# Kernel optimization log

Hardware: AMD Instinct MI355X
Metric: run time of the kernel (lower is better)

## Reference

```python
"""One layer of a chunk-causal hybrid streaming-encoder trunk (Griffin-style gated parallel merge).

Inputs:
  x : (BATCH, SEQ, D_MODEL) float32 residual stream
  p : (DEPTH, BATCH, SEQ, PLE_DIM) float32 per-layer input embeddings
  learned parameters stacked over DEPTH (see setup_inputs)
Output:
  (BATCH, SEQ, D_MODEL) float32

Per layer:
  u = RMSNorm(h); z = u @ W_in (single combined projection, columns partitioned into
  SWA q/k/v, FoX q/k/v, FoX forget-gate logits, two per-channel branch gates)
  branch A: sliding-window GQA (window 128 = 2 chunks, block-causal chunk mask) with ALiBi
            and learned per-head attention sinks, computed in banded 128-query blocks
  branch B: forgetting attention (FoX): logits + cumsum(log f) decay bias, per-frame causal,
            swept over 128-query blocks
  each branch projected to D_MODEL, merged by sigmoid gates, one output projection, residual add
  squared-ReLU MLP (pre-RMSNorm), residual add
  per-layer embedding: h += sigmoid(RMSNorm(h) @ W_g) * (p[i] @ W_p)
Final RMSNorm.
"""
import jax, jax.numpy as jnp
from jax import lax
import numpy as np

D_MODEL = 1024
BATCH = 2
SEQ = 8192
DEPTH = 1

CHUNK = 64
PLE_DIM = 256
HEAD_DIM = 64
SWA_HEADS = 8
SWA_KV_HEADS = 2
SWA_GROUP = SWA_HEADS // SWA_KV_HEADS
WINDOW = 128
SWA_BLOCK = WINDOW
FOX_HEADS = 8
FOX_BLOCK = 128
D_FF = 4 * D_MODEL
N_BRANCH = 2
RMS_EPS = 1e-6

SWA_Q = SWA_HEADS * HEAD_DIM
SWA_KV = SWA_KV_HEADS * HEAD_DIM
FOX_W = FOX_HEADS * HEAD_DIM
GATE_W = N_BRANCH * D_MODEL
SPLIT_POINTS = tuple(np.cumsum([SWA_Q, SWA_KV, SWA_KV, FOX_W, FOX_W, FOX_W, FOX_HEADS]).tolist())
D_IN = SPLIT_POINTS[-1] + GATE_W


def alibi_slopes(n_heads):
    return jnp.asarray(np.array([2.0 ** (-8.0 * (h + 1) / n_heads) for h in range(n_heads)], dtype=np.float32))


def rms_norm(x, g):
    x32 = x.astype(jnp.float32)
    y = x32 * lax.rsqrt(jnp.mean(jnp.square(x32), axis=-1, keepdims=True) + RMS_EPS)
    return (y * g.astype(jnp.float32)).astype(x.dtype)


def sliding_window_attention(q, k, v, sinks):
    """q: (B,S,SWA_HEADS,hd); k,v: (B,S,SWA_KV_HEADS,hd); sinks: (SWA_HEADS,). Returns (B,S,SWA_Q)."""
    B, S = q.shape[0], q.shape[1]
    nb = S // SWA_BLOCK
    SB = SWA_BLOCK
    qb = q.reshape(B, nb, SB, SWA_KV_HEADS, SWA_GROUP, HEAD_DIM)
    kb = k.reshape(B, nb, SB, SWA_KV_HEADS, HEAD_DIM)
    vb = v.reshape(B, nb, SB, SWA_KV_HEADS, HEAD_DIM)

    def band(t):
        prev = jnp.pad(t[:, :-1], ((0, 0), (1, 0), (0, 0), (0, 0), (0, 0)))
        return jnp.concatenate([prev, t], axis=2)

    k_band, v_band = band(kb), band(vb)
    s = jnp.einsum('bnqkgd,bnskd->bnkgqs', qb, k_band).astype(jnp.float32) * (HEAD_DIM ** -0.5)

    qi = jnp.arange(SB)[:, None] + SB
    si = jnp.arange(2 * SB)[None, :]
    chunk_diff = qi // CHUNK - si // CHUNK
    band_ok = (chunk_diff >= 0) & (chunk_diff <= WINDOW // CHUNK)
    real_key = (jnp.arange(nb)[:, None, None] > 0) | (si >= SB)[None]
    mask = band_ok[None] & real_key

    slopes = alibi_slopes(SWA_HEADS).reshape(SWA_KV_HEADS, SWA_GROUP)
    alibi = -slopes[:, :, None, None] * jnp.abs(qi - si).astype(jnp.float32)
    s = jnp.where(mask[None, :, None, None], s + alibi[None, None], -jnp.inf)

    sink = jnp.broadcast_to(sinks.astype(jnp.float32).reshape(SWA_KV_HEADS, SWA_GROUP)[None, None, :, :, None, None],
                            s.shape[:-1] + (1,))
    probs = jax.nn.softmax(jnp.concatenate([s, sink], axis=-1), axis=-1)[..., :-1]
    out = jnp.einsum('bnkgqs,bnskd->bnqkgd', probs.astype(v.dtype), v_band)
    return out.reshape(B, S, SWA_Q)


def forgetting_attention(q, k, v, f_logit):
    """FoX: q,k,v (B,S,FOX_HEADS,hd); f_logit (B,S,FOX_HEADS). Per-frame causal. Returns (B,S,FOX_W)."""
    B, S = q.shape[0], q.shape[1]
    nb = S // FOX_BLOCK
    log_f = jax.nn.log_sigmoid(f_logit.astype(jnp.float32))
    c = jnp.cumsum(log_f, axis=1)
    c_k = c.transpose(0, 2, 1)
    kh = k.transpose(0, 2, 1, 3)
    vh = v.transpose(0, 2, 1, 3)
    q_blocks = q.reshape(B, nb, FOX_BLOCK, FOX_HEADS, HEAD_DIM).transpose(1, 0, 3, 2, 4)
    c_blocks = c.reshape(B, nb, FOX_BLOCK, FOX_HEADS).transpose(1, 0, 3, 2)
    k_pos = jnp.arange(S)
    scale = HEAD_DIM ** -0.5

    def one_block(args):
        qb, cq, n = args
        s = jnp.einsum('bhqd,bhsd->bhqs', qb, kh).astype(jnp.float32) * scale
        s = s + cq[..., None] - c_k[:, :, None, :]
        q_pos = n * FOX_BLOCK + jnp.arange(FOX_BLOCK)
        s = jnp.where((k_pos[None, :] <= q_pos[:, None])[None, None], s, -jnp.inf)
        probs = jax.nn.softmax(s, axis=-1)
        return jnp.einsum('bhqs,bhsd->bhqd', probs.astype(vh.dtype), vh)

    out = lax.map(one_block, (q_blocks, c_blocks, jnp.arange(nb, dtype=jnp.int32)))
    return out.transpose(1, 0, 3, 2, 4).reshape(B, S, FOX_W)


def setup_inputs(seed: int = 0) -> dict:
    key = jax.random.key(seed)
    ks = jax.random.split(key, 18)

    def dense(k, fan_in, fan_out):
        return jax.random.normal(k, (DEPTH, fan_in, fan_out), jnp.float32) * fan_in ** -0.5

    def gain(k, shape):
        return 1.0 + 0.02 * jax.random.normal(k, shape, jnp.float32)

    return {
        "x": jax.random.normal(ks[0], (BATCH, SEQ, D_MODEL), jnp.float32),
        "p": jax.random.normal(ks[1], (DEPTH, BATCH, SEQ, PLE_DIM), jnp.float32),
        "g_mix": gain(ks[2], (DEPTH, D_MODEL)),
        "w_in": dense(ks[3], D_MODEL, D_IN),
        "b_forget": 3.0 + 0.5 * jax.random.normal(ks[4], (DEPTH, FOX_HEADS), jnp.float32),
        "swa_sinks": 0.5 * jax.random.normal(ks[5], (DEPTH, SWA_HEADS), jnp.float32),
        "w_br_swa": dense(ks[6], SWA_Q, D_MODEL),
        "w_br_fox": dense(ks[7], FOX_W, D_MODEL),
        "w_mix_out": dense(ks[8], D_MODEL, D_MODEL),
        "g_mlp": gain(ks[9], (DEPTH, D_MODEL)),
        "w_ff1": dense(ks[10], D_MODEL, D_FF),
        "w_ff2": dense(ks[11], D_FF, D_MODEL),
        "g_ple": gain(ks[12], (DEPTH, D_MODEL)),
        "w_ple_gate": dense(ks[13], D_MODEL, D_MODEL),
        "w_ple_proj": dense(ks[14], PLE_DIM, D_MODEL),
        "g_final": gain(ks[15], (D_MODEL,)),
    }


def reference(x, p, g_mix, w_in, b_forget, swa_sinks, w_br_swa, w_br_fox, w_mix_out,
              g_mlp, w_ff1, w_ff2, g_ple, w_ple_gate, w_ple_proj, g_final):
    B, S = x.shape[0], x.shape[1]
    h = x
    for i in range(DEPTH):
        u = rms_norm(h, g_mix[i])
        z = u @ w_in[i]
        q_a, k_a, v_a, q_b, k_b, v_b, f_b, gate_logits = jnp.split(z, SPLIT_POINTS, axis=-1)
        y_a = sliding_window_attention(
            q_a.reshape(B, S, SWA_HEADS, HEAD_DIM),
            k_a.reshape(B, S, SWA_KV_HEADS, HEAD_DIM),
            v_a.reshape(B, S, SWA_KV_HEADS, HEAD_DIM),
            swa_sinks[i]) @ w_br_swa[i]
        y_b = forgetting_attention(
            q_b.reshape(B, S, FOX_HEADS, HEAD_DIM),
            k_b.reshape(B, S, FOX_HEADS, HEAD_DIM),
            v_b.reshape(B, S, FOX_HEADS, HEAD_DIM),
            f_b + b_forget[i]) @ w_br_fox[i]
        gates = jax.nn.sigmoid(gate_logits).reshape(B, S, N_BRANCH, D_MODEL)
        mixed = gates[:, :, 0] * y_a + gates[:, :, 1] * y_b
        h = h + mixed @ w_mix_out[i]
        u = rms_norm(h, g_mlp[i])
        h = h + jnp.square(jax.nn.relu(u @ w_ff1[i])) @ w_ff2[i]
        ple_gate = jax.nn.sigmoid(rms_norm(h, g_ple[i]) @ w_ple_gate[i])
        h = h + ple_gate * (p[i] @ w_ple_proj[i])
    return rms_norm(h, g_final)
```

## Files before the change

kernel.hip:

```cpp
#include <hip/hip_runtime.h>
#include <hip/hip_cooperative_groups.h>
#include <cstdio>
#include <cstdint>
__device__ __forceinline__ int fresh_lane() { int l; asm volatile("v_mbcnt_lo_u32_b32 %0, -1, 0\n\tv_mbcnt_hi_u32_b32 %0, -1, %0" : "=v"(l)); return l; }

namespace pg8 {

#define PG8_LAS __attribute__((address_space(3)))
typedef unsigned short bf16_t;
typedef short bf16x8 __attribute__((ext_vector_type(8)));
typedef float f32x4 __attribute__((ext_vector_type(4)));
typedef unsigned u32x4 __attribute__((ext_vector_type(4)));
constexpr int BM = 256, BK = 64, HALF = 128, HTB = HALF * BK * 2  , STAGE_BYTES = 8 * HTB, NXCD = 8, WGM = 8;

__host__ __device__ __forceinline__ int lds_byte(int r, int c) { const int st = (r >> 4) * 2 + (c >> 5), rr = r & 15, cc = c & 31, ob = rr * 64 + cc * 2; return st * 1024 + (ob ^ (((ob >> 9) & 1) << 5)); }
__host__ __device__ __forceinline__ void stage_rc(int b, int& R, int& C) { const int st = b / 1024, sb = b % 1024, swz = sb ^ (((sb >> 9) & 1) << 5); R = (st >> 1) * 16 + swz / 64; C = (st & 1) * 32 + (swz % 64) / 2; }
__host__ __device__ __forceinline__ int perm32(int rho) { const int n = rho >> 4, i = rho & 15; return 8 * (i >> 2) + 4 * n + (i & 3); }

struct Unit { int pm, pn; };
struct Gemm { const bf16_t* A; const bf16_t* Bt; int M, N, K, lda; };

struct StaticOrder {
    int nM, nN, nwg, G, c;
    __host__ __device__ void init(int M, int N, int G_, int c_) { nM = M / BM; nN = N / BM; nwg = nM * nN; G = G_; c = c_; }
    __host__ __device__ bool next(int i, Unit& u) const {
        const long L = (long)i * G + c; if (L >= nwg) return false;
        int wgid = (int)L; { const int q = nwg / NXCD, r = nwg % NXCD, xcd = wgid % NXCD, off = wgid / NXCD; wgid = (xcd < r ? xcd * (q + 1) : r * (q + 1) + (xcd - r) * q) + off; }
        const int nig = WGM * nN, gid = wgid / nig, fm = gid * WGM, gsz = (nM - fm) < WGM ? (nM - fm) : WGM;
        u.pm = fm + ((wgid % nig) % gsz); u.pn = (wgid % nig) / gsz; return true;
    }
    __device__ __forceinline__ void a_ready(const Unit&) const {}
    __device__ __forceinline__ void done(const Unit&) const {}
};

__device__ __forceinline__ unsigned cvt_pk_bf16(float lo, float hi) { unsigned r; asm volatile("v_cvt_pk_bf16_f32 %0, %1, %2" : "=v"(r) : "v"(lo), "v"(hi)); return r; }
typedef float f32x2 __attribute__((ext_vector_type(2)));
struct OneUnit { int pm, pn; __device__ bool next(int i, Unit& u) const { if (i) return false; u.pm = pm; u.pn = pn; return true; } __device__ __forceinline__ void a_ready(const Unit&) const {} __device__ __forceinline__ void done(const Unit&) const {} };
constexpr int ZP = 4352;
constexpr float C2F = 0.125f * 1.4426950408889634f;
__device__ __forceinline__ float sigmoidf_fast(float x) { return __builtin_amdgcn_rcpf(1.0f + __builtin_amdgcn_exp2f(-1.4426950408889634f * x)); }
__device__ __forceinline__ f32x4 bf4_lo(unsigned a, unsigned b) { return (f32x4){__uint_as_float(a << 16), __uint_as_float(a & 0xffff0000u), __uint_as_float(b << 16), __uint_as_float(b & 0xffff0000u)}; }
__device__ __forceinline__ u32x4 pack8(f32x4 v0, f32x4 v1) { u32x4 w; w.x = cvt_pk_bf16(v0[0], v0[1]); w.y = cvt_pk_bf16(v0[2], v0[3]); w.z = cvt_pk_bf16(v1[0], v1[1]); w.w = cvt_pk_bf16(v1[2], v1[3]); return w; }
__device__ __forceinline__ float rstd_from_stats(const float* st, int row) { const f32x4* s = (const f32x4*)(st + (size_t)row * 16); const f32x4 a = s[0], b = s[1], c = s[2], d = s[3];
    const float t = ((a[0] + a[1]) + (a[2] + a[3])) + ((b[0] + b[1]) + (b[2] + b[3])) + ((c[0] + c[1]) + (c[2] + c[3])) + ((d[0] + d[1]) + (d[2] + d[3])); return 1.0f / sqrtf(t * (1.0f / 1024.0f) + 1e-6f); }
#define EPI_ROWS(...) _Pragma("unroll") for (int ai = 0; ai < 2; ++ai) _Pragma("unroll") for (int m = 0; m < 4; ++m) { const int row = u.pm * BM + ai * HALF + wr * 64 + m * 16 + fr; __VA_ARGS__ asm volatile("" ::: "memory"); }
#define EPI_COLS(...) _Pragma("unroll") for (int bj = 0; bj < 2; ++bj) { const int col = u.pn * BM + bj * HALF + wc * 32 + 8 * fq; const f32x4 a0 = acc[ai][bj][m][0], a1 = acc[ai][bj][m][1]; __VA_ARGS__ }
struct EpiZ { static constexpr bool PERM = true, AFTER_DRAIN = false; bf16_t* Z; unsigned* NM; int pn_off;
    __device__ __forceinline__ void operator()(const f32x4 (&acc)[2][2][4][2], const Unit& u, int wr, int wc, int fr, int fq) const {
        const int pn = u.pn + pn_off; const int mode = (pn >= 9) ? 2 : ((pn == 0 || pn == 1 || pn == 3 || pn == 4) ? 1 : 0);
        const bool nrm = (pn >= 3 && pn <= 6); float mx0 = 0.f, mx1 = 0.f;
        EPI_ROWS( bf16_t* rowp = Z + (size_t)row * ZP; EPI_COLS( f32x4 v0 = a0, v1 = a1;
            if (mode == 1) { v0 = v0 * C2F; v1 = v1 * C2F; }
            else if (mode == 2) { _Pragma("unroll") for (int e = 0; e < 4; ++e) { v0[e] = sigmoidf_fast(v0[e]); v1[e] = sigmoidf_fast(v1[e]); } }
            if (nrm) { float ss = ((v0[0] * v0[0] + v0[1] * v0[1]) + (v0[2] * v0[2] + v0[3] * v0[3])) + ((v1[0] * v1[0] + v1[1] * v1[1]) + (v1[2] * v1[2] + v1[3] * v1[3]));
                ss += __shfl_xor(ss, 16); ss += __shfl_xor(ss, 32); if (bj == 0) mx0 = fmaxf(mx0, ss); else mx1 = fmaxf(mx1, ss); }
            *(u32x4*)(rowp + col + pn_off * BM) = pack8(v0, v1); ) )
        if (nrm) {
#pragma unroll
            for (int o = 1; o < 16; o <<= 1) { mx0 = fmaxf(mx0, __shfl_xor(mx0, o)); mx1 = fmaxf(mx1, __shfl_xor(mx1, o)); }
            if (fr == 0 && fq == 0) {
                const int isk = (pn >= 5), cr = (pn - (isk ? 5 : 3)) * 4 + (wc >> 1), half = wc & 1;
                unsigned* b0 = isk ? NM + 1024 + ((u.pm >> 5) * 8 + cr) * 2 + half : NM + (u.pm * 8 + cr) * 2 + half;
                atomicMax(b0, __float_as_uint(mx0 * 1.0001f)); atomicMax(b0 + 4, __float_as_uint(mx1 * 1.0001f));
            } }
    } };
#define EPI_GROUP(NR, ...) _Pragma("unroll") for (int ai = 0; ai < 2; ++ai) _Pragma("unroll") for (int mg = 0; mg < 4; mg += NR) { __VA_ARGS__ asm volatile("" ::: "memory"); }
#define EPI_ROWOF(mm) (u.pm * BM + ai * HALF + wr * 64 + (mm) * 16 + fr)
#define EPI_COLOF(bj) (u.pn * BM + (bj) * HALF + wc * 32 + 8 * fq)
struct EpiT1 { static constexpr bool PERM = true, AFTER_DRAIN = false; const bf16_t* G; bf16_t* T;
    __device__ __forceinline__ void operator()(const f32x4 (&acc)[2][2][4][2], const Unit& u, int wr, int wc, int fr, int fq) const {
        EPI_GROUP(4, u32x4 g[4][2];
            _Pragma("unroll") for (int i = 0; i < 4; ++i) _Pragma("unroll") for (int bj = 0; bj < 2; ++bj) g[i][bj] = *(const u32x4*)(G + (size_t)EPI_ROWOF(mg + i) * ZP + EPI_COLOF(bj));
            _Pragma("unroll") for (int i = 0; i < 4; ++i) _Pragma("unroll") for (int bj = 0; bj < 2; ++bj)
                *(u32x4*)(T + (size_t)EPI_ROWOF(mg + i) * 1024 + EPI_COLOF(bj)) = pack8(acc[ai][bj][mg + i][0] * bf4_lo(g[i][bj].x, g[i][bj].y), acc[ai][bj][mg + i][1] * bf4_lo(g[i][bj].z, g[i][bj].w)); )
    } };
struct EpiMix { static constexpr bool PERM = true, AFTER_DRAIN = false; const bf16_t* G; const bf16_t* T; bf16_t* O;
    __device__ __forceinline__ void operator()(const f32x4 (&acc)[2][2][4][2], const Unit& u, int wr, int wc, int fr, int fq) const {
        EPI_GROUP(4, u32x4 g[4][2]; u32x4 t[4][2];
            _Pragma("unroll") for (int i = 0; i < 4; ++i) _Pragma("unroll") for (int bj = 0; bj < 2; ++bj) { g[i][bj] = *(const u32x4*)(G + (size_t)EPI_ROWOF(mg + i) * ZP + EPI_COLOF(bj));
                t[i][bj] = *(const u32x4*)(T + (size_t)EPI_ROWOF(mg + i) * 1024 + EPI_COLOF(bj)); }
            _Pragma("unroll") for (int i = 0; i < 4; ++i) _Pragma("unroll") for (int bj = 0; bj < 2; ++bj) {
                const f32x4 v0 = bf4_lo(t[i][bj].x, t[i][bj].y) + acc[ai][bj][mg + i][0] * bf4_lo(g[i][bj].x, g[i][bj].y), v1 = bf4_lo(t[i][bj].z, t[i][bj].w) + acc[ai][bj][mg + i][1] * bf4_lo(g[i][bj].z, g[i][bj].w);
                *(u32x4*)(O + (size_t)EPI_ROWOF(mg + i) * 1024 + EPI_COLOF(bj)) = pack8(v0, v1); } )
    } };
template <bool BASE_BF16> struct EpiRes { static constexpr bool PERM = true, AFTER_DRAIN = false; const void* base; bf16_t* hb; float* st;
    __device__ __forceinline__ void operator()(const f32x4 (&acc)[2][2][4][2], const Unit& u, int wr, int wc, int fr, int fq) const {
        EPI_GROUP(4, f32x4 b[4][2][2];
            _Pragma("unroll") for (int i = 0; i < 4; ++i) _Pragma("unroll") for (int bj = 0; bj < 2; ++bj) { const size_t off = (size_t)EPI_ROWOF(mg + i) * 1024 + EPI_COLOF(bj);
                if constexpr (BASE_BF16) { const u32x4 r = *(const u32x4*)((const bf16_t*)base + off); b[i][bj][0] = bf4_lo(r.x, r.y); b[i][bj][1] = bf4_lo(r.z, r.w); }
                else { const float* bp = (const float*)base + off; b[i][bj][0] = *(const f32x4*)bp; b[i][bj][1] = *(const f32x4*)(bp + 4); } }
            _Pragma("unroll") for (int i = 0; i < 4; ++i) { float ss = 0.f; const int row = EPI_ROWOF(mg + i);
                _Pragma("unroll") for (int bj = 0; bj < 2; ++bj) { const size_t off = (size_t)row * 1024 + EPI_COLOF(bj); const f32x4 h0 = b[i][bj][0] + acc[ai][bj][mg + i][0], h1 = b[i][bj][1] + acc[ai][bj][mg + i][1];
                    *(u32x4*)(hb + off) = pack8(h0, h1);
                    ss += ((h0[0] * h0[0] + h0[1] * h0[1]) + (h0[2] * h0[2] + h0[3] * h0[3])) + ((h1[0] * h1[0] + h1[1] * h1[1]) + (h1[2] * h1[2] + h1[3] * h1[3])); }
                ss += __shfl_xor(ss, 16); ss += __shfl_xor(ss, 32); if (fq == 0) st[(size_t)row * 16 + u.pn * 4 + wc] = ss; } )
    } };
struct EpiRelu2 { static constexpr bool PERM = true, AFTER_DRAIN = false; const float* st; bf16_t* O;
    __device__ __forceinline__ void operator()(const f32x4 (&acc)[2][2][4][2], const Unit& u, int wr, int wc, int fr, int fq) const {
        float rsv[2][4];
        _Pragma("unroll") for (int ai = 0; ai < 2; ++ai) { _Pragma("unroll") for (int m = 0; m < 4; ++m) rsv[ai][m] = rstd_from_stats(st, u.pm * BM + ai * HALF + wr * 64 + m * 16 + fr);
            asm volatile("" : "+v"(rsv[ai][0]), "+v"(rsv[ai][1]), "+v"(rsv[ai][2]), "+v"(rsv[ai][3]) :: "memory"); }
        EPI_ROWS( const float rs = rsv[ai][m]; EPI_COLS( f32x4 v0 = a0 * rs, v1 = a1 * rs;
            _Pragma("unroll") for (int e = 0; e < 4; ++e) { const float x0 = fmaxf(v0[e], 0.f), x1 = fmaxf(v1[e], 0.f); v0[e] = x0 * x0; v1[e] = x1 * x1; }
            *(u32x4*)(O + (size_t)row * 4096 + col) = pack8(v0, v1); ) )
    } };
struct EpiPP { static constexpr bool PERM = true, AFTER_DRAIN = false; bf16_t* T;
    __device__ __forceinline__ void operator()(const f32x4 (&acc)[2][2][4][2], const Unit& u, int wr, int wc, int fr, int fq) const {
        EPI_ROWS( EPI_COLS( *(u32x4*)(T + (size_t)row * 1024 + col) = pack8(a0, a1); ) )
    } };
struct EpiPle { static constexpr bool PERM = true, AFTER_DRAIN = false; const float* st_in; const bf16_t* T; const bf16_t* hsrc; bf16_t* out; float* st;
    __device__ __forceinline__ void operator()(const f32x4 (&acc)[2][2][4][2], const Unit& u, int wr, int wc, int fr, int fq) const {
        float rsv[2][4];
        _Pragma("unroll") for (int ai = 0; ai < 2; ++ai) { _Pragma("unroll") for (int m = 0; m < 4; ++m) rsv[ai][m] = rstd_from_stats(st_in, u.pm * BM + ai * HALF + wr * 64 + m * 16 + fr);
            asm volatile("" : "+v"(rsv[ai][0]), "+v"(rsv[ai][1]), "+v"(rsv[ai][2]), "+v"(rsv[ai][3]) :: "memory"); }
        EPI_GROUP(2, u32x4 hv[2][2]; u32x4 tv[2][2];
            _Pragma("unroll") for (int i = 0; i < 2; ++i) _Pragma("unroll") for (int bj = 0; bj < 2; ++bj) { const size_t off = (size_t)EPI_ROWOF(mg + i) * 1024 + EPI_COLOF(bj);
                    hv[i][bj] = *(const u32x4*)(hsrc + off); tv[i][bj] = *(const u32x4*)(T + off); }
            _Pragma("unroll") for (int i = 0; i < 2; ++i) { float ss = 0.f; const int row = EPI_ROWOF(mg + i); const float rs = rsv[ai][mg + i];
                _Pragma("unroll") for (int bj = 0; bj < 2; ++bj) { const size_t off = (size_t)row * 1024 + EPI_COLOF(bj);
                    f32x4 g0 = acc[ai][bj][mg + i][0] * rs, g1 = acc[ai][bj][mg + i][1] * rs; _Pragma("unroll") for (int e = 0; e < 4; ++e) { g0[e] = sigmoidf_fast(g0[e]); g1[e] = sigmoidf_fast(g1[e]); }
                    const f32x4 h0 = bf4_lo(hv[i][bj].x, hv[i][bj].y) + g0 * bf4_lo(tv[i][bj].x, tv[i][bj].y), h1 = bf4_lo(hv[i][bj].z, hv[i][bj].w) + g1 * bf4_lo(tv[i][bj].z, tv[i][bj].w);
                    *(u32x4*)(out + off) = pack8(h0, h1);
                    ss += ((h0[0] * h0[0] + h0[1] * h0[1]) + (h0[2] * h0[2] + h0[3] * h0[3])) + ((h1[0] * h1[0] + h1[1] * h1[1]) + (h1[2] * h1[2] + h1[3] * h1[3])); }
                ss += __shfl_xor(ss, 16); ss += __shfl_xor(ss, 32); if (fq == 0) st[(size_t)row * 16 + u.pn * 4 + wc] = ss; } )
    } };
struct EpiNone { static constexpr bool PERM = true, AFTER_DRAIN = false; float* sink;
    __device__ __forceinline__ void operator()(const f32x4 (&acc)[2][2][4][2], const Unit& u, int wr, int wc, int fr, int fq) const {
        if (acc[0][0][0][0][0] == 1.2345e33f) sink[0] = 1.f;
    } };

template <class Epi, class Sched, bool ALIGN_EPI = false, bool SP2 = false>
__device__ __forceinline__ void gemm_phase(PG8_LAS unsigned char* lds, const Gemm g, const Sched& S, const Epi& E, const int wave_s) {
    const int tid = wave_s * 64 + fresh_lane(), wid = wave_s, lane = tid & 63, wr = wid >> 2, wc = wid & 3, fr = lane & 15, fq = lane >> 4;
    const int K = g.K, nt = K / BK;
    unsigned voffA[2], voffB[2];
#pragma unroll
    for (int i = 0; i < 2; ++i) { int R, C; stage_rc(tid * 16 + i * 8192, R, C); const int Rb = Epi::PERM ? ((R & ~31) + perm32(R & 31)) : R;
        voffA[i] = (unsigned)(R * g.lda + C) * 2u; voffB[i] = (unsigned)(Rb * K + C) * 2u; }
    const size_t kstep = (size_t)(BK * 2);
    const size_t hstepA = (size_t)HALF * g.lda * 2, hstepB = (size_t)HALF * K * 2;
    const size_t tstepA = 2 * hstepA, tstepB = 2 * hstepB;
    const unsigned ldsw = (unsigned)wid * 1024u;
    const int aoff = lds_byte(wr * 64 + fr, fq * 8), boff = lds_byte(wc * 32 + fr, fq * 8);
#define PG8_SA(b, h) (((b) * 2 + (h)) * HTB)
#define PG8_SB(b, h) ((4 + (b) * 2 + (h)) * HTB)
#define PG8_STAGE(bufoff, gbase, voff) do { _Pragma("unroll") for (int _i = 0; _i < 2; ++_i) \
        __builtin_amdgcn_global_load_lds((const unsigned*)((const char*)(gbase) + (voff)[_i]), (PG8_LAS unsigned*)(lds + (bufoff) + ldsw + _i * 8192), 16, 0, 0); } while (0)
#define PG8_LDA(dst, b, h) do { _Pragma("unroll") for (int m = 0; m < 4; ++m) _Pragma("unroll") for (int k = 0; k < 2; ++k) dst[m][k] = *(const PG8_LAS bf16x8*)(lds + PG8_SA(b, h) + aoff + m * 2048 + k * 1024); } while (0)
#define PG8_LDB(dst, b, h) do { _Pragma("unroll") for (int n = 0; n < 2; ++n) _Pragma("unroll") for (int k = 0; k < 2; ++k) dst[n][k] = *(const PG8_LAS bf16x8*)(lds + PG8_SB(b, h) + boff + n * 2048 + k * 1024); } while (0)
#define PG8_MMA(ai, bj, At, Bt) do { __builtin_amdgcn_s_setprio(1); _Pragma("unroll") for (int m = 0; m < 4; ++m) _Pragma("unroll") for (int n = 0; n < 2; ++n) _Pragma("unroll") for (int k = 0; k < 2; ++k) \
        acc[ai][bj][m][n] = __builtin_amdgcn_mfma_f32_16x16x32_bf16(Bt[n][k], At[m][k], acc[ai][bj][m][n], 0, 0, 0); __builtin_amdgcn_s_setprio(0); } while (0)
#define PG8_WAIT_V(n) asm volatile("s_waitcnt vmcnt(" #n ")" ::: "memory")
#define PG8_WAIT_L(n) asm volatile("s_waitcnt lgkmcnt(" #n ")" ::: "memory")
#define PG8_BAR __builtin_amdgcn_s_barrier()
#define PG8_SCHED __builtin_amdgcn_sched_barrier(0)
    Unit cur, nxt; int ui = 0;
    if (!S.next(0, cur)) return;
    f32x4 acc[2][2][4][2];
#pragma unroll
    for (int a = 0; a < 2; ++a)
#pragma unroll
        for (int b = 0; b < 2; ++b)
#pragma unroll
            for (int m = 0; m < 4; ++m)
#pragma unroll
                for (int n = 0; n < 2; ++n) acc[a][b][m][n] = (f32x4){0.f, 0.f, 0.f, 0.f};
    bf16x8 At[4][2], B0[2][2], B1[2][2];
    const char* cA = (const char*)g.A + (size_t)cur.pm * tstepA; const char* cB = (const char*)g.Bt + (size_t)cur.pn * tstepB;
    S.a_ready(cur);
    if constexpr (SP2) {
        PG8_STAGE(PG8_SB(0, 0), cB, voffB); PG8_STAGE(PG8_SB(0, 1), cB + hstepB, voffB); PG8_STAGE(PG8_SA(0, 0), cA, voffA); PG8_STAGE(PG8_SA(0, 1), cA + hstepA, voffA);
        if (wr == 1) PG8_BAR;
        PG8_WAIT_V(2); PG8_BAR;
        PG8_STAGE(PG8_SB(1, 0), cB + kstep, voffB); PG8_STAGE(PG8_SA(1, 0), cA + kstep, voffA); PG8_STAGE(PG8_SB(1, 1), cB + hstepB + kstep, voffB);
        PG8_WAIT_V(6); PG8_BAR;
    } else {
        PG8_STAGE(PG8_SB(0, 0), cB, voffB); PG8_STAGE(PG8_SA(0, 0), cA, voffA); PG8_STAGE(PG8_SB(0, 1), cB + hstepB, voffB); PG8_STAGE(PG8_SA(0, 1), cA + hstepA, voffA);
        if (wr == 1) PG8_BAR;
        PG8_WAIT_V(4); PG8_BAR;
        PG8_STAGE(PG8_SB(1, 0), cB + kstep, voffB); PG8_STAGE(PG8_SA(1, 0), cA + kstep, voffA); PG8_STAGE(PG8_SB(1, 1), cB + hstepB + kstep, voffB);
        PG8_WAIT_V(6); PG8_BAR;
    }
    for (;;) {
        const bool has_next = S.next(ui + 1, nxt);
        const char* nA = has_next ? (const char*)g.A + (size_t)nxt.pm * tstepA : cA; const char* nB = has_next ? (const char*)g.Bt + (size_t)nxt.pn * tstepB : cB;
        for (int t = 0; t < nt; t += 2) {
            const bool last = (t == nt - 2);
            const char* a1 = cA + (size_t)(t + 1) * kstep;
            const char* a2 = last ? nA : cA + (size_t)(t + 2) * kstep; const char* b2 = last ? nB : cB + (size_t)(t + 2) * kstep;
            const char* a3 = a2 + kstep; const char* b3 = b2 + kstep;
            if (last && has_next) S.a_ready(nxt);
            if constexpr (SP2) {
            PG8_LDB(B0, 0, 0); PG8_LDB(B1, 0, 1); PG8_SCHED; PG8_LDA(At, 0, 0); PG8_STAGE(PG8_SA(1, 1), a1 + hstepA, voffA);
            PG8_WAIT_V(8); PG8_WAIT_L(0); PG8_BAR; PG8_MMA(0, 0, At, B0); PG8_MMA(0, 1, At, B1); PG8_BAR; PG8_SCHED;
            PG8_LDA(At, 0, 1); PG8_STAGE(PG8_SB(0, 0), b2, voffB); PG8_STAGE(PG8_SB(0, 1), b2 + hstepB, voffB); PG8_STAGE(PG8_SA(0, 0), a2, voffA);
            PG8_WAIT_V(8); PG8_WAIT_L(0); PG8_BAR; PG8_MMA(1, 0, At, B0); PG8_MMA(1, 1, At, B1); PG8_BAR; PG8_SCHED;
            PG8_LDB(B0, 1, 0); PG8_LDB(B1, 1, 1); PG8_SCHED; PG8_LDA(At, 1, 0); PG8_STAGE(PG8_SA(0, 1), a2 + hstepA, voffA);
            PG8_WAIT_V(8); PG8_WAIT_L(0); PG8_BAR; PG8_MMA(0, 0, At, B0); PG8_MMA(0, 1, At, B1); PG8_BAR; PG8_SCHED;
            PG8_LDA(At, 1, 1); PG8_STAGE(PG8_SB(1, 0), b3, voffB); PG8_STAGE(PG8_SB(1, 1), b3 + hstepB, voffB); PG8_STAGE(PG8_SA(1, 0), a3, voffA);
            PG8_WAIT_V(8); PG8_WAIT_L(0); PG8_BAR; PG8_MMA(1, 0, At, B0); PG8_MMA(1, 1, At, B1); PG8_BAR; PG8_SCHED;
            } else {
            PG8_LDB(B0, 0, 0); PG8_SCHED; PG8_LDA(At, 0, 0); PG8_STAGE(PG8_SA(1, 1), a1 + hstepA, voffA);
            PG8_WAIT_L(8); PG8_BAR; PG8_WAIT_L(0); PG8_MMA(0, 0, At, B0); PG8_BAR; PG8_SCHED;
            PG8_LDB(B1, 0, 1); PG8_STAGE(PG8_SB(0, 0), b2, voffB);
            PG8_BAR; PG8_WAIT_L(0); PG8_MMA(0, 1, At, B1); PG8_BAR;
            PG8_LDA(At, 0, 1); PG8_STAGE(PG8_SA(0, 0), a2, voffA);
            PG8_BAR; PG8_WAIT_L(0); PG8_MMA(1, 0, At, B0); PG8_BAR; PG8_SCHED;
            PG8_STAGE(PG8_SB(0, 1), b2 + hstepB, voffB);
            PG8_WAIT_V(6); PG8_BAR; PG8_MMA(1, 1, At, B1); PG8_BAR;
            PG8_LDB(B0, 1, 0); PG8_SCHED; PG8_LDA(At, 1, 0); PG8_STAGE(PG8_SA(0, 1), a2 + hstepA, voffA);
            PG8_WAIT_L(8); PG8_BAR; PG8_WAIT_L(0); PG8_MMA(0, 0, At, B0); PG8_BAR; PG8_SCHED;
            PG8_LDB(B1, 1, 1); PG8_STAGE(PG8_SB(1, 0), b3, voffB);
            PG8_BAR; PG8_WAIT_L(0); PG8_MMA(0, 1, At, B1); PG8_BAR;
            PG8_LDA(At, 1, 1); PG8_STAGE(PG8_SA(1, 0), a3, voffA);
            PG8_BAR; PG8_WAIT_L(0); PG8_MMA(1, 0, At, B0); PG8_BAR; PG8_SCHED;
            PG8_STAGE(PG8_SB(1, 1), b3 + hstepB, voffB);
            PG8_WAIT_V(6); PG8_BAR; PG8_MMA(1, 1, At, B1); PG8_BAR;
            }
        }
        if constexpr (ALIGN_EPI) { if (wr == 0) PG8_BAR; }
        if constexpr (!Epi::AFTER_DRAIN) { E(acc, cur, wr, wc, fr, fq); S.done(cur); }
        if (!has_next) break;
#pragma unroll
        for (int a = 0; a < 2; ++a)
#pragma unroll
            for (int b = 0; b < 2; ++b)
#pragma unroll
                for (int m = 0; m < 4; ++m)
#pragma unroll
                    for (int n = 0; n < 2; ++n) acc[a][b][m][n] = (f32x4){0.f, 0.f, 0.f, 0.f};
        cur = nxt; cA = nA; cB = nB; ++ui;
        if constexpr (ALIGN_EPI) { if (wr == 1) PG8_BAR; }
    }
    PG8_WAIT_V(0);
    if constexpr (!ALIGN_EPI) { if (wr == 0) PG8_BAR; }
    PG8_BAR;
    if constexpr (Epi::AFTER_DRAIN) { E.fused(acc, cur, wr, wc, fr, fq, lds, wid, lane); S.done(cur); }
#undef PG8_SA
#undef PG8_SB
#undef PG8_STAGE
#undef PG8_LDA
#undef PG8_LDB
#undef PG8_MMA
#undef PG8_WAIT_V
#undef PG8_WAIT_L
#undef PG8_BAR
#undef PG8_SCHED
}
}
#ifndef PG8_SP2
#define PG8_SP2 true
#endif
#ifndef PG8_ALIGN
#define PG8_ALIGN true
#endif
// ... 458 lines not shown
#pragma unroll
            for (int j = 0; j < 4; ++j) v[j] = xr[64 * j]; }
        for (int m = gw; m < M; m += NGW) {
            f32x4 vn[4]; const int mn = (m + NGW < M) ? m + NGW : m;
            { const GAS f32x4* xr = (const GAS f32x4*)(x + (size_t)mn * D) + p0_lane;
#pragma unroll
              for (int j = 0; j < 4; ++j) vn[j] = xr[64 * j]; }
            float ss = 0.f;
#pragma unroll
            for (int j = 0; j < 4; ++j) ss += (v[j].x * v[j].x + v[j].y * v[j].y) + (v[j].z * v[j].z + v[j].w * v[j].w);
            float a8[8];
#pragma unroll
            for (int h = 0; h < 8; ++h) { float a = 0.f;
#pragma unroll
                for (int j = 0; j < 4; ++j) { const f32x4 w = ((const LAS f32x4*)wfT)[h * 256 + 64 * j + p0_lane]; a += (v[j].x * w.x + v[j].y * w.y) + (v[j].z * w.z + v[j].w * w.w); }
                a8[h] = a; }
#pragma unroll
            for (int o = 1; o < 64; o <<= 1) { ss += __shfl_xor(ss, o);
#pragma unroll
                for (int h = 0; h < 8; ++h) a8[h] += __shfl_xor(a8[h], o); }
            const float rstd = 1.f / sqrtf(ss * (1.f / D) + RMS_EPS);
            float fsel = a8[0];
#pragma unroll
            for (int h = 1; h < 8; ++h) fsel = (p0_lane == h) ? a8[h] : fsel;
            if (p0_lane < 8) { const float xf = fsel * rstd + bfg; const float ls = fminf(xf, 0.f) - log1pf(expf(-fabsf(xf)));
                LF[(size_t)((m >> 13) * 8 + p0_lane) * T + (m & (T - 1))] = ls; }
            GAS unsigned long long* o8 = (GAS unsigned long long*)(XN + (size_t)m * D) + p0_lane;
#pragma unroll
            for (int j = 0; j < 4; ++j) { const f32x4 y = v[j] * rstd * gm4[j];
                o8[64 * j] = (unsigned long long)pk2(y.x, y.y) | ((unsigned long long)pk2(y.z, y.w) << 32); }
#pragma unroll
            for (int j = 0; j < 4; ++j) v[j] = vn[j];
        }
        for (int i = gw * 64 + p0_lane; i < M * PLE / 32; i += NGW * 64) { f32x4 a[8];
#pragma unroll
            for (int q = 0; q < 4; ++q) { a[2 * q] = ((const GAS f32x4*)p_in)[2 * (i + q * (M * PLE / 32))]; a[2 * q + 1] = ((const GAS f32x4*)p_in)[2 * (i + q * (M * PLE / 32)) + 1]; }
#pragma unroll
            for (int q = 0; q < 4; ++q) { v4u o; o.x = pk2(a[2 * q].x, a[2 * q].y); o.y = pk2(a[2 * q].z, a[2 * q].w); o.z = pk2(a[2 * q + 1].x, a[2 * q + 1].y); o.w = pk2(a[2 * q + 1].z, a[2 * q + 1].w); ((GAS v4u*)PB)[i + q * (M * PLE / 32)] = o; } }
        LAS float* scr = (LAS float*)(F.lds + F.wave * 8704);
        constexpr int I_IN = (D / 64) * (NZ / 32);
        for (int it = gw; it < I_IN; it += NGW) p0_transpose_item(w_in, DIN_SRC, D, NZ, 2304, 8, nullptr, WIN_t, scr, it, p0_lane);
    }
    grid.sync();

    for (int bh = blockIdx.x; bh < 16; bh += gridDim.x) {
        const int c_lane = fresh_lane(), c_tid = F.wave * 64 + c_lane;
        const GAS f32x4* src = (const GAS f32x4*)(LF + (size_t)bh * T) + c_tid * 4;
        f32x4 v[4]; float run = 0.f;
#pragma unroll
        for (int j = 0; j < 4; ++j) { v[j] = src[j];
#pragma unroll
            for (int e = 0; e < 4; ++e) { run += v[j][e]; v[j][e] = run; } }
        float sc = run;
#pragma unroll
        for (int o = 1; o < 64; o <<= 1) { const float n = __shfl_up(sc, o); if (c_lane >= o) sc += n; }
        LAS float* wt = (LAS float*)F.lds;
        if (c_lane == 63) wt[F.wave] = sc;
        __syncthreads();
        float woff = 0.f;
        for (int w = 0; w < F.wave; ++w) woff += wt[w];
        const float off = woff + sc - run;
        GAS f32x4* dst = (GAS f32x4*)(CB + (size_t)bh * T) + c_tid * 4;
#pragma unroll
        for (int j = 0; j < 4; ++j) dst[j] = (v[j] + off) * (-LOG2E);
        __syncthreads();
    }
    {
        pg8::Gemm g{XN, WIN_t, M, NZ, D, D}; pg8::StaticOrder S; S.init(M, NZ, F.G, (int)blockIdx.x);
        pg8::EpiZ E{Z, NM, 0};
        pg8::gemm_phase<pg8::EpiZ, pg8::StaticOrder, PG8_ALIGN, PG8_SP2>(F.lds, g, S, E, F.wave);
    }
    {
        const int nfive = (M / 256) * (NZ / 256) - 4 * F.G;
        const int nconv = (nfive > 0 && nfive < F.G) ? F.G - nfive : F.G, cidx = (nfive > 0 && nfive < F.G) ? (int)blockIdx.x - nfive : (int)blockIdx.x;
        if (cidx >= 0) {
            const int w_lane = fresh_lane();
            LAS float* scr = (LAS float*)(F.lds + F.wave * 8704);
            constexpr int I_A = (512 / 64) * (D / 32), I_MIX = (D / 64) * (D / 32), I_1 = (D / 64) * (FF / 32), I_2 = (FF / 64) * (D / 32), I_P = (PLE / 64) * (D / 32);
            constexpr int NITEMS = 2 * I_A + I_MIX + I_1 + I_2 + I_MIX + I_P;
            for (int it = cidx * NWAVES + F.wave; it < NITEMS; it += nconv * NWAVES) {
                int r = it;
                if (r < I_A) { p0_transpose_item(w_br_swa, D, 512, D, 1 << 30, 0, nullptr, WA_t, scr, r, w_lane); continue; } r -= I_A;
                if (r < I_A) { p0_transpose_item(w_br_fox, D, 512, D, 1 << 30, 0, nullptr, WB_t, scr, r, w_lane); continue; } r -= I_A;
                if (r < I_MIX) { p0_transpose_item(w_mix, D, D, D, 1 << 30, 0, nullptr, WMIX_t, scr, r, w_lane); continue; } r -= I_MIX;
                if (r < I_1) { p0_transpose_item(w_ff1, FF, D, FF, 1 << 30, 0, g_mlp, W1_t, scr, r, w_lane); continue; } r -= I_1;
                if (r < I_2) { p0_transpose_item(w_ff2, D, FF, D, 1 << 30, 0, nullptr, W2_t, scr, r, w_lane); continue; } r -= I_2;
                if (r < I_MIX) { p0_transpose_item(w_pg, D, D, D, 1 << 30, 0, g_ple, WG_t, scr, r, w_lane); continue; } r -= I_MIX;
                p0_transpose_item(w_pp, D, PLE, D, 1 << 30, 0, nullptr, WP_t, scr, r, w_lane);
            }
        }
    }
    GRID_BAR();

    {
        unsigned* qctr = (unsigned*)(ws + WS_CTL) + 3584;
        volatile LAS unsigned* qslot = (volatile LAS unsigned*)(F.lds + RING_BYTES + 16);
        for (;;) {
            { const int l_ = fresh_lane(); if (F.wave == 0 && l_ == 0) qslot[0] = __hip_atomic_fetch_add(qctr, 1u, __ATOMIC_RELAXED, __HIP_MEMORY_SCOPE_AGENT); }
            __syncthreads();
            const int idx = __builtin_amdgcn_readfirstlane((int)qslot[0]);
            __syncthreads();
            if (idx >= 64 + 512 + 512) break;
            if (idx < 64) {
                continue;
            } else if (idx < 64 + 512) {
                const int j = idx - 64, qb = 31 - (j >> 4), bh = j & 15, b = bh >> 3, h = bh & 7;
                const attn_body::bf16* Zb = (const attn_body::bf16*)Z + (size_t)b * T * NZ;
                const attn_body::bf16* Qh = Zb + 768 + h * 64; const attn_body::bf16* Kh = Zb + 1280 + h * 64; const attn_body::bf16* Vh = Zb + 1792 + h * 64;
                const float* cb = CB + (size_t)bh * T;
                const float km = sqrtf(__uint_as_float(NM[1024 + bh * 2]) + __uint_as_float(NM[1024 + bh * 2 + 1]));
                const int pmA = b * 32 + qb;
                const float qkA = 2.04f * km * sqrtf(__uint_as_float(NM[(pmA * 8 + h) * 2]) + __uint_as_float(NM[(pmA * 8 + h) * 2 + 1]));
                attn_body::attn_unit<24>(F.wave, qb, Qh, Kh, Vh, (attn_body::bf16*)Qh, cb, qkA, (char*)lds);
            } else {
                const int j = idx - 64 - 512, bh = j >> 5, qb = j & 31, b = bh >> 3, h = bh & 7;
                const attn_body::bf16* Zb = (const attn_body::bf16*)Z + (size_t)b * T * NZ;
                const attn_body::bf16* Qh = Zb + h * 64; const attn_body::bf16* Kh = Zb + 512 + (h >> 2) * 64; const attn_body::bf16* Vh = Zb + 640 + (h >> 2) * 64;
                const float slope2 = exp2f(-(float)(h + 1)) * LOG2E, sink2 = sinks[h] * LOG2E;
                attn_body::swa_unit(F.wave, qb, Qh, Kh, Vh, (attn_body::bf16*)Qh, slope2, sink2, (char*)lds);
            }
        }
    }
    GRID_BAR();

    {
        pg8::StaticOrder S; S.init(M, D, F.G, (int)blockIdx.x);
        { pg8::Gemm g{Z, WA_t, M, D, 512, NZ}; pg8::EpiT1 E{Z + 2304, (bf16*)out}; pg8::gemm_phase<pg8::EpiT1, pg8::StaticOrder, PG8_ALIGN, PG8_SP2>(F.lds, g, S, E, F.wave); }
        { pg8::Gemm g{Z + 768, WB_t, M, D, 512, NZ}; pg8::EpiMix E{Z + 3328, (const bf16*)out, XN}; pg8::gemm_phase<pg8::EpiMix, pg8::StaticOrder, PG8_ALIGN, PG8_SP2>(F.lds, g, S, E, F.wave); }
    }
    GRID_BAR();

    {
        pg8::Gemm g{XN, WMIX_t, M, D, D, D}; pg8::StaticOrder S; S.init(M, D, F.G, (int)blockIdx.x);
        pg8::EpiRes<false> E{x, HN, ST1};
        pg8::gemm_phase<pg8::EpiRes<false>, pg8::StaticOrder, PG8_ALIGN, PG8_SP2>(F.lds, g, S, E, F.wave);
    }
    GRID_BAR();

    {
        pg8::Gemm g{HN, W1_t, M, FF, D, D}; pg8::StaticOrder S; S.init(M, FF, F.G, (int)blockIdx.x);
        pg8::EpiRelu2 E{ST1, HB};
        pg8::gemm_phase<pg8::EpiRelu2, pg8::StaticOrder, PG8_ALIGN, PG8_SP2>(F.lds, g, S, E, F.wave);
    }
    GRID_BAR();

    {
        pg8::Gemm g{HB, W2_t, M, D, FF, FF}; pg8::StaticOrder S; S.init(M, D, F.G, (int)blockIdx.x);
        pg8::EpiRes<true> E{HN, XN, ST2};
        pg8::gemm_phase<pg8::EpiRes<true>, pg8::StaticOrder, PG8_ALIGN, PG8_SP2>(F.lds, g, S, E, F.wave);
    }
    GRID_BAR();

    {
        pg8::StaticOrder S; S.init(M, D, F.G, (int)blockIdx.x);
        { pg8::Gemm g{PB, WP_t, M, D, PLE, PLE}; pg8::EpiPP E{PP}; pg8::gemm_phase<pg8::EpiPP, pg8::StaticOrder, PG8_ALIGN, PG8_SP2>(F.lds, g, S, E, F.wave); }
        { pg8::Gemm g{XN, WG_t, M, D, D, D}; pg8::EpiPle E{ST2, PP, XN, HN, ST3}; pg8::gemm_phase<pg8::EpiPle, pg8::StaticOrder, PG8_ALIGN, PG8_SP2>(F.lds, g, S, E, F.wave); }
    }
    GRID_BAR();

    const int f_lane = fresh_lane();
    for (int m = gw; m < M; m += NGW) {
// ... 32 lines not shown
```

Baseline: 759.8 us.

## Fuse both branch projections into one paired GEMM accumulating gated sum

Replaces two sequential branch-projection GEMMs, which went through a bf16 temporary, with one paired schedule. Each output tile is computed as two consecutive K-passes sharing the same accumulator: the first pass rescales the accumulator by g0/g1 and the second multiplies by g1. This removes the intermediate T write/read round-trip and one bf16 rounding, but divides by a gate clamped to 1e-20, which risks precision loss when g1 is tiny. The PLE bf16 conversion also moves from the phase-0 critical path to the converter blocks, and the cumsum loop is shifted to other blocks when the grid is large.

```diff
diff --git a/kernel.hip b/kernel.hip
--- a/kernel.hip
+++ b/kernel.hip
@@ -17,7 +17,7 @@
 __host__ __device__ __forceinline__ void stage_rc(int b, int& R, int& C) { const int st = b / 1024, sb = b % 1024, swz = sb ^ (((sb >> 9) & 1) << 5); R = (st >> 1) * 16 + swz / 64; C = (st & 1) * 32 + (swz % 64) / 2; }
 __host__ __device__ __forceinline__ int perm32(int rho) { const int n = rho >> 4, i = rho & 15; return 8 * (i >> 2) + 4 * n + (i & 3); }
 
-struct Unit { int pm, pn; };
+struct Unit { int pm, pn, part; };
 struct Gemm { const bf16_t* A; const bf16_t* Bt; int M, N, K, lda; };
 
 struct StaticOrder {
@@ -45,7 +45,7 @@
     const float t = ((a[0] + a[1]) + (a[2] + a[3])) + ((b[0] + b[1]) + (b[2] + b[3])) + ((c[0] + c[1]) + (c[2] + c[3])) + ((d[0] + d[1]) + (d[2] + d[3])); return 1.0f / sqrtf(t * (1.0f / 1024.0f) + 1e-6f); }
 #define EPI_ROWS(...) _Pragma("unroll") for (int ai = 0; ai < 2; ++ai) _Pragma("unroll") for (int m = 0; m < 4; ++m) { const int row = u.pm * BM + ai * HALF + wr * 64 + m * 16 + fr; __VA_ARGS__ asm volatile("" ::: "memory"); }
 #define EPI_COLS(...) _Pragma("unroll") for (int bj = 0; bj < 2; ++bj) { const int col = u.pn * BM + bj * HALF + wc * 32 + 8 * fq; const f32x4 a0 = acc[ai][bj][m][0], a1 = acc[ai][bj][m][1]; __VA_ARGS__ }
-struct EpiZ { static constexpr bool PERM = true, AFTER_DRAIN = false; bf16_t* Z; unsigned* NM; int pn_off;
+struct EpiZ { static constexpr bool PERM = true, AFTER_DRAIN = false, PAIRED = false; bf16_t* Z; unsigned* NM; int pn_off;
     __device__ __forceinline__ void operator()(const f32x4 (&acc)[2][2][4][2], const Unit& u, int wr, int wc, int fr, int fq) const {
         const int pn = u.pn + pn_off; const int mode = (pn >= 9) ? 2 : ((pn == 0 || pn == 1 || pn == 3 || pn == 4) ? 1 : 0);
         const bool nrm = (pn >= 3 && pn <= 6); float mx0 = 0.f, mx1 = 0.f;
@@ -67,14 +67,14 @@
 #define EPI_GROUP(NR, ...) _Pragma("unroll") for (int ai = 0; ai < 2; ++ai) _Pragma("unroll") for (int mg = 0; mg < 4; mg += NR) { __VA_ARGS__ asm volatile("" ::: "memory"); }
 #define EPI_ROWOF(mm) (u.pm * BM + ai * HALF + wr * 64 + (mm) * 16 + fr)
 #define EPI_COLOF(bj) (u.pn * BM + (bj) * HALF + wc * 32 + 8 * fq)
-struct EpiT1 { static constexpr bool PERM = true, AFTER_DRAIN = false; const bf16_t* G; bf16_t* T;
+struct EpiT1 { static constexpr bool PERM = true, AFTER_DRAIN = false, PAIRED = false; const bf16_t* G; bf16_t* T;
     __device__ __forceinline__ void operator()(const f32x4 (&acc)[2][2][4][2], const Unit& u, int wr, int wc, int fr, int fq) const {
         EPI_GROUP(4, u32x4 g[4][2];
             _Pragma("unroll") for (int i = 0; i < 4; ++i) _Pragma("unroll") for (int bj = 0; bj < 2; ++bj) g[i][bj] = *(const u32x4*)(G + (size_t)EPI_ROWOF(mg + i) * ZP + EPI_COLOF(bj));
             _Pragma("unroll") for (int i = 0; i < 4; ++i) _Pragma("unroll") for (int bj = 0; bj < 2; ++bj)
                 *(u32x4*)(T + (size_t)EPI_ROWOF(mg + i) * 1024 + EPI_COLOF(bj)) = pack8(acc[ai][bj][mg + i][0] * bf4_lo(g[i][bj].x, g[i][bj].y), acc[ai][bj][mg + i][1] * bf4_lo(g[i][bj].z, g[i][bj].w)); )
     } };
-struct EpiMix { static constexpr bool PERM = true, AFTER_DRAIN = false; const bf16_t* G; const bf16_t* T; bf16_t* O;
+struct EpiMix { static constexpr bool PERM = true, AFTER_DRAIN = false, PAIRED = false; const bf16_t* G; const bf16_t* T; bf16_t* O;
     __device__ __forceinline__ void operator()(const f32x4 (&acc)[2][2][4][2], const Unit& u, int wr, int wc, int fr, int fq) const {
         EPI_GROUP(4, u32x4 g[4][2]; u32x4 t[4][2];
             _Pragma("unroll") for (int i = 0; i < 4; ++i) _Pragma("unroll") for (int bj = 0; bj < 2; ++bj) { g[i][bj] = *(const u32x4*)(G + (size_t)EPI_ROWOF(mg + i) * ZP + EPI_COLOF(bj));
@@ -83,7 +83,7 @@
                 const f32x4 v0 = bf4_lo(t[i][bj].x, t[i][bj].y) + acc[ai][bj][mg + i][0] * bf4_lo(g[i][bj].x, g[i][bj].y), v1 = bf4_lo(t[i][bj].z, t[i][bj].w) + acc[ai][bj][mg + i][1] * bf4_lo(g[i][bj].z, g[i][bj].w);
                 *(u32x4*)(O + (size_t)EPI_ROWOF(mg + i) * 1024 + EPI_COLOF(bj)) = pack8(v0, v1); } )
     } };
-template <bool BASE_BF16> struct EpiRes { static constexpr bool PERM = true, AFTER_DRAIN = false; const void* base; bf16_t* hb; float* st;
+template <bool BASE_BF16> struct EpiRes { static constexpr bool PERM = true, AFTER_DRAIN = false, PAIRED = false; const void* base; bf16_t* hb; float* st;
     __device__ __forceinline__ void operator()(const f32x4 (&acc)[2][2][4][2], const Unit& u, int wr, int wc, int fr, int fq) const {
         EPI_GROUP(4, f32x4 b[4][2][2];
             _Pragma("unroll") for (int i = 0; i < 4; ++i) _Pragma("unroll") for (int bj = 0; bj < 2; ++bj) { const size_t off = (size_t)EPI_ROWOF(mg + i) * 1024 + EPI_COLOF(bj);
@@ -95,7 +95,7 @@
                     ss += ((h0[0] * h0[0] + h0[1] * h0[1]) + (h0[2] * h0[2] + h0[3] * h0[3])) + ((h1[0] * h1[0] + h1[1] * h1[1]) + (h1[2] * h1[2] + h1[3] * h1[3])); }
                 ss += __shfl_xor(ss, 16); ss += __shfl_xor(ss, 32); if (fq == 0) st[(size_t)row * 16 + u.pn * 4 + wc] = ss; } )
     } };
-struct EpiRelu2 { static constexpr bool PERM = true, AFTER_DRAIN = false; const float* st; bf16_t* O;
+struct EpiRelu2 { static constexpr bool PERM = true, AFTER_DRAIN = false, PAIRED = false; const float* st; bf16_t* O;
     __device__ __forceinline__ void operator()(const f32x4 (&acc)[2][2][4][2], const Unit& u, int wr, int wc, int fr, int fq) const {
         float rsv[2][4];
         _Pragma("unroll") for (int ai = 0; ai < 2; ++ai) { _Pragma("unroll") for (int m = 0; m < 4; ++m) rsv[ai][m] = rstd_from_stats(st, u.pm * BM + ai * HALF + wr * 64 + m * 16 + fr);
@@ -104,11 +104,11 @@
             _Pragma("unroll") for (int e = 0; e < 4; ++e) { const float x0 = fmaxf(v0[e], 0.f), x1 = fmaxf(v1[e], 0.f); v0[e] = x0 * x0; v1[e] = x1 * x1; }
             *(u32x4*)(O + (size_t)row * 4096 + col) = pack8(v0, v1); ) )
     } };
-struct EpiPP { static constexpr bool PERM = true, AFTER_DRAIN = false; bf16_t* T;
+struct EpiPP { static constexpr bool PERM = true, AFTER_DRAIN = false, PAIRED = false; bf16_t* T;
     __device__ __forceinline__ void operator()(const f32x4 (&acc)[2][2][4][2], const Unit& u, int wr, int wc, int fr, int fq) const {
         EPI_ROWS( EPI_COLS( *(u32x4*)(T + (size_t)row * 1024 + col) = pack8(a0, a1); ) )
     } };
-struct EpiPle { static constexpr bool PERM = true, AFTER_DRAIN = false; const float* st_in; const bf16_t* T; const bf16_t* hsrc; bf16_t* out; float* st;
+struct EpiPle { static constexpr bool PERM = true, AFTER_DRAIN = false, PAIRED = false; const float* st_in; const bf16_t* T; const bf16_t* hsrc; bf16_t* out; float* st;
     __device__ __forceinline__ void operator()(const f32x4 (&acc)[2][2][4][2], const Unit& u, int wr, int wc, int fr, int fq) const {
         float rsv[2][4];
         _Pragma("unroll") for (int ai = 0; ai < 2; ++ai) { _Pragma("unroll") for (int m = 0; m < 4; ++m) rsv[ai][m] = rstd_from_stats(st_in, u.pm * BM + ai * HALF + wr * 64 + m * 16 + fr);
@@ -124,9 +124,31 @@
                     ss += ((h0[0] * h0[0] + h0[1] * h0[1]) + (h0[2] * h0[2] + h0[3] * h0[3])) + ((h1[0] * h1[0] + h1[1] * h1[1]) + (h1[2] * h1[2] + h1[3] * h1[3])); }
                 ss += __shfl_xor(ss, 16); ss += __shfl_xor(ss, 32); if (fq == 0) st[(size_t)row * 16 + u.pn * 4 + wc] = ss; } )
     } };
-struct EpiNone { static constexpr bool PERM = true, AFTER_DRAIN = false; float* sink;
+struct EpiNone { static constexpr bool PERM = true, AFTER_DRAIN = false, PAIRED = false; float* sink;
     __device__ __forceinline__ void operator()(const f32x4 (&acc)[2][2][4][2], const Unit& u, int wr, int wc, int fr, int fq) const {
         if (acc[0][0][0][0][0] == 1.2345e33f) sink[0] = 1.f;
+    } };
+
+struct PairOrder { StaticOrder so; __device__ __forceinline__ bool next(int i, Unit& u) const { if (!so.next(i >> 1, u)) return false; u.part = i & 1; return true; }
+    __device__ __forceinline__ void a_ready(const Unit&) const {} __device__ __forceinline__ void done(const Unit&) const {} };
+struct EpiPair { static constexpr bool PERM = true, AFTER_DRAIN = false, PAIRED = true; const bf16_t* G0; const bf16_t* G1; bf16_t* O; size_t oA, oB;
+    __device__ __forceinline__ size_t offA(const Unit& u) const { return u.part ? oA : 0; }
+    __device__ __forceinline__ size_t offB(const Unit& u) const { return u.part ? oB : 0; }
+    __device__ __forceinline__ static f32x4 clampg(f32x4 g) { return (f32x4){fmaxf(g[0], 1e-20f), fmaxf(g[1], 1e-20f), fmaxf(g[2], 1e-20f), fmaxf(g[3], 1e-20f)}; }
+    __device__ __forceinline__ static f32x4 rcp4(f32x4 g) { return (f32x4){__builtin_amdgcn_rcpf(g[0]), __builtin_amdgcn_rcpf(g[1]), __builtin_amdgcn_rcpf(g[2]), __builtin_amdgcn_rcpf(g[3])}; }
+    __device__ __forceinline__ void pair(f32x4 (&acc)[2][2][4][2], const Unit& u, int wr, int wc, int fr, int fq) const {
+        if (u.part == 0) {
+            EPI_GROUP(4, u32x4 g0[4][2]; u32x4 g1[4][2];
+                _Pragma("unroll") for (int i = 0; i < 4; ++i) _Pragma("unroll") for (int bj = 0; bj < 2; ++bj) { const size_t off = (size_t)EPI_ROWOF(mg + i) * ZP + EPI_COLOF(bj); g0[i][bj] = *(const u32x4*)(G0 + off); g1[i][bj] = *(const u32x4*)(G1 + off); }
+                _Pragma("unroll") for (int i = 0; i < 4; ++i) _Pragma("unroll") for (int bj = 0; bj < 2; ++bj) {
+                    acc[ai][bj][mg + i][0] = acc[ai][bj][mg + i][0] * (bf4_lo(g0[i][bj].x, g0[i][bj].y) * rcp4(clampg(bf4_lo(g1[i][bj].x, g1[i][bj].y))));
+                    acc[ai][bj][mg + i][1] = acc[ai][bj][mg + i][1] * (bf4_lo(g0[i][bj].z, g0[i][bj].w) * rcp4(clampg(bf4_lo(g1[i][bj].z, g1[i][bj].w)))); } )
+        } else {
+            EPI_GROUP(4, u32x4 g1[4][2];
+                _Pragma("unroll") for (int i = 0; i < 4; ++i) _Pragma("unroll") for (int bj = 0; bj < 2; ++bj) g1[i][bj] = *(const u32x4*)(G1 + (size_t)EPI_ROWOF(mg + i) * ZP + EPI_COLOF(bj));
+                _Pragma("unroll") for (int i = 0; i < 4; ++i) _Pragma("unroll") for (int bj = 0; bj < 2; ++bj)
+                    *(u32x4*)(O + (size_t)EPI_ROWOF(mg + i) * 1024 + EPI_COLOF(bj)) = pack8(acc[ai][bj][mg + i][0] * clampg(bf4_lo(g1[i][bj].x, g1[i][bj].y)), acc[ai][bj][mg + i][1] * clampg(bf4_lo(g1[i][bj].z, g1[i][bj].w))); )
+        }
     } };
 
 template <class Epi, class Sched, bool ALIGN_EPI = false, bool SP2 = false>
@@ -167,6 +189,7 @@
                 for (int n = 0; n < 2; ++n) acc[a][b][m][n] = (f32x4){0.f, 0.f, 0.f, 0.f};
     bf16x8 At[4][2], B0[2][2], B1[2][2];
     const char* cA = (const char*)g.A + (size_t)cur.pm * tstepA; const char* cB = (const char*)g.Bt + (size_t)cur.pn * tstepB;
+    if constexpr (Epi::PAIRED) { cA += E.offA(cur); cB += E.offB(cur); }
     S.a_ready(cur);
     if constexpr (SP2) {
         PG8_STAGE(PG8_SB(0, 0), cB, voffB); PG8_STAGE(PG8_SB(0, 1), cB + hstepB, voffB); PG8_STAGE(PG8_SA(0, 0), cA, voffA); PG8_STAGE(PG8_SA(0, 1), cA + hstepA, voffA);
@@ -183,7 +206,8 @@
     }
     for (;;) {
         const bool has_next = S.next(ui + 1, nxt);
-        const char* nA = has_next ? (const char*)g.A + (size_t)nxt.pm * tstepA : cA; const char* nB = has_next ? (const char*)g.Bt + (size_t)nxt.pn * tstepB : cB;
+        size_t oa_ = 0, ob_ = 0; if constexpr (Epi::PAIRED) { if (has_next) { oa_ = E.offA(nxt); ob_ = E.offB(nxt); } }
+        const char* nA = has_next ? (const char*)g.A + (size_t)nxt.pm * tstepA + oa_ : cA; const char* nB = has_next ? (const char*)g.Bt + (size_t)nxt.pn * tstepB + ob_ : cB;
         for (int t = 0; t < nt; t += 2) {
             const bool last = (t == nt - 2);
             const char* a1 = cA + (size_t)(t + 1) * kstep;
@@ -219,8 +243,9 @@
             }
         }
         if constexpr (ALIGN_EPI) { if (wr == 0) PG8_BAR; }
-        if constexpr (!Epi::AFTER_DRAIN) { E(acc, cur, wr, wc, fr, fq); S.done(cur); }
+        if constexpr (Epi::PAIRED) { E.pair(acc, cur, wr, wc, fr, fq); } else if constexpr (!Epi::AFTER_DRAIN) { E(acc, cur, wr, wc, fr, fq); S.done(cur); }
         if (!has_next) break;
+        if (!Epi::PAIRED || nxt.part == 0)
 #pragma unroll
         for (int a = 0; a < 2; ++a)
 #pragma unroll
@@ -745,18 +770,14 @@
 #pragma unroll
             for (int j = 0; j < 4; ++j) v[j] = vn[j];
         }
-        for (int i = gw * 64 + p0_lane; i < M * PLE / 32; i += NGW * 64) { f32x4 a[8];
-#pragma unroll
-            for (int q = 0; q < 4; ++q) { a[2 * q] = ((const GAS f32x4*)p_in)[2 * (i + q * (M * PLE / 32))]; a[2 * q + 1] = ((const GAS f32x4*)p_in)[2 * (i + q * (M * PLE / 32)) + 1]; }
-#pragma unroll
-            for (int q = 0; q < 4; ++q) { v4u o; o.x = pk2(a[2 * q].x, a[2 * q].y); o.y = pk2(a[2 * q].z, a[2 * q].w); o.z = pk2(a[2 * q + 1].x, a[2 * q + 1].y); o.w = pk2(a[2 * q + 1].z, a[2 * q + 1].w); ((GAS v4u*)PB)[i + q * (M * PLE / 32)] = o; } }
         LAS float* scr = (LAS float*)(F.lds + F.wave * 8704);
         constexpr int I_IN = (D / 64) * (NZ / 32);
         for (int it = gw; it < I_IN; it += NGW) p0_transpose_item(w_in, DIN_SRC, D, NZ, 2304, 8, nullptr, WIN_t, scr, it, p0_lane);
     }
     grid.sync();
 
-    for (int bh = blockIdx.x; bh < 16; bh += gridDim.x) {
+    for (int bh = (F.G >= 96) ? (int)blockIdx.x - 64 : (int)blockIdx.x; bh < 16; bh += (int)gridDim.x) {
+        if (bh < 0) continue;
         const int c_lane = fresh_lane(), c_tid = F.wave * 64 + c_lane;
         const GAS f32x4* src = (const GAS f32x4*)(LF + (size_t)bh * T) + c_tid * 4;
         f32x4 v[4]; float run = 0.f;
@@ -789,6 +810,11 @@
         if (cidx >= 0) {
             const int w_lane = fresh_lane();
             LAS float* scr = (LAS float*)(F.lds + F.wave * 8704);
+            for (int i = (cidx * NWAVES + F.wave) * 64 + w_lane; i < M * PLE / 32; i += nconv * NWAVES * 64) { f32x4 a[8];
+#pragma unroll
+            for (int q = 0; q < 4; ++q) { a[2 * q] = ((const GAS f32x4*)p_in)[2 * (i + q * (M * PLE / 32))]; a[2 * q + 1] = ((const GAS f32x4*)p_in)[2 * (i + q * (M * PLE / 32)) + 1]; }
+#pragma unroll
+            for (int q = 0; q < 4; ++q) { v4u o; o.x = pk2(a[2 * q].x, a[2 * q].y); o.y = pk2(a[2 * q].z, a[2 * q].w); o.z = pk2(a[2 * q + 1].x, a[2 * q + 1].y); o.w = pk2(a[2 * q + 1].z, a[2 * q + 1].w); ((GAS v4u*)PB)[i + q * (M * PLE / 32)] = o; } }
             constexpr int I_A = (512 / 64) * (D / 32), I_MIX = (D / 64) * (D / 32), I_1 = (D / 64) * (FF / 32), I_2 = (FF / 64) * (D / 32), I_P = (PLE / 64) * (D / 32);
             constexpr int NITEMS = 2 * I_A + I_MIX + I_1 + I_2 + I_MIX + I_P;
             for (int it = cidx * NWAVES + F.wave; it < NITEMS; it += nconv * NWAVES) {
@@ -837,9 +863,9 @@
     GRID_BAR();
 
     {
-        pg8::StaticOrder S; S.init(M, D, F.G, (int)blockIdx.x);
-        { pg8::Gemm g{Z, WA_t, M, D, 512, NZ}; pg8::EpiT1 E{Z + 2304, (bf16*)out}; pg8::gemm_phase<pg8::EpiT1, pg8::StaticOrder, PG8_ALIGN, PG8_SP2>(F.lds, g, S, E, F.wave); }
-        { pg8::Gemm g{Z + 768, WB_t, M, D, 512, NZ}; pg8::EpiMix E{Z + 3328, (const bf16*)out, XN}; pg8::gemm_phase<pg8::EpiMix, pg8::StaticOrder, PG8_ALIGN, PG8_SP2>(F.lds, g, S, E, F.wave); }
+        pg8::PairOrder S; S.so.init(M, D, F.G, (int)blockIdx.x);
+        pg8::Gemm g{Z, WA_t, M, D, 512, NZ}; pg8::EpiPair E{Z + 2304, Z + 3328, XN, (size_t)768 * 2, (size_t)(WS_WB - WS_WA)};
+        pg8::gemm_phase<pg8::EpiPair, pg8::PairOrder, PG8_ALIGN, PG8_SP2>(F.lds, g, S, E, F.wave);
     }
     GRID_BAR();
 
```

After: 742.4 us. 1.02x faster.
